# Kernel tuning notes

Measured on AMD Instinct MI355X. Metric: run time of the kernel, lower is better.

## Reference

```python
"""Hybrid decoder residual block (DEPTH layers), Griffin-style parallel gated branches.

Per layer:
  h  = x + RMSNorm_post_mix( MixerBlock( RMSNorm_pre_mix(x) ) )
  out = h + RMSNorm_post_ffn( SwiGLU( RMSNorm_pre_ffn(h) ) )
MixerBlock: one combined input projection whose columns are partitioned into
  [attn q | attn k | attn v | gMLP channel projection (u,v) | gate_attn | gate_gmlp].
  Branch A: causal sliding-window (128) grouped-query attention with ALiBi and
            learned per-head attention sinks, computed in banded 128-blocks.
  Branch B: chunked (128) causal gMLP spatial gating u * (W_s LN(v) + b), one
            lower-triangular 128x128 W_s per channel group.
  Each branch is projected to D_MODEL, merged by per-channel sigmoid gates
  computed from the normalised input, then one output projection.
Inputs: x (BATCH, SEQ, D_MODEL) float32; weights stacked with a leading DEPTH axis.
Output: (BATCH, SEQ, D_MODEL).
"""
import jax, jax.numpy as jnp
from jax import lax
import numpy as np

D_MODEL = 1024
BATCH = 32
SEQ = 2048
DEPTH = 1

EPS = 1e-6
LN_EPS = 1e-5
N_Q_HEADS = 8
N_KV_HEADS = 2
HEAD_DIM = 64
Q_PER_KV = N_Q_HEADS // N_KV_HEADS
ATTN_WIDTH = N_Q_HEADS * HEAD_DIM
KV_WIDTH = N_KV_HEADS * HEAD_DIM
WINDOW = 128
BLOCK = 128
GMLP_GROUPS = 4
GMLP_GROUP_WIDTH = 128
GMLP_WIDTH = GMLP_GROUPS * GMLP_GROUP_WIDTH
CHUNK = 128
D_FF = -(-8 * D_MODEL // (3 * 256)) * 256
IN_WIDTH = ATTN_WIDTH + 2 * KV_WIDTH + 2 * GMLP_WIDTH + 2 * D_MODEL


def rms_norm(x, g):
    xf = x.astype(jnp.float32)
    y = xf * lax.rsqrt(jnp.mean(xf * xf, axis=-1, keepdims=True) + EPS)
    return (y * g.astype(jnp.float32)).astype(x.dtype)


def layer_norm(x, g, b):
    xf = x.astype(jnp.float32)
    mu = jnp.mean(xf, axis=-1, keepdims=True)
    var = jnp.mean(jnp.square(xf - mu), axis=-1, keepdims=True)
    y = (xf - mu) * lax.rsqrt(var + LN_EPS)
    return (y * g.astype(jnp.float32) + b.astype(jnp.float32)).astype(x.dtype)


def alibi_slopes(n_heads):
    return 2.0 ** (-8.0 * jnp.arange(1, n_heads + 1, dtype=jnp.float32) / n_heads)


def banded_sink_attention(q, k, v, sinks):
    """q: (B,S,HQ,HD); k,v: (B,S,HKV,HD); sinks: (HQ,). Returns (B,S,HQ*HD)."""
    B, S = q.shape[0], q.shape[1]
    nb = S // BLOCK
    qb = q.reshape(B, nb, BLOCK, N_KV_HEADS, Q_PER_KV, HEAD_DIM)
    pad = ((0, 0), (BLOCK, 0), (0, 0), (0, 0))
    kp = jnp.pad(k, pad).reshape(B, nb + 1, BLOCK, N_KV_HEADS, HEAD_DIM)
    vp = jnp.pad(v, pad).reshape(B, nb + 1, BLOCK, N_KV_HEADS, HEAD_DIM)
    kb = jnp.concatenate([kp[:, :-1], kp[:, 1:]], axis=2)
    vb = jnp.concatenate([vp[:, :-1], vp[:, 1:]], axis=2)
    scale = HEAD_DIM ** -0.5
    s = jnp.einsum('bnqhgd,bnkhd->bhgnqk', qb, kb).astype(jnp.float32) * scale
    a = jnp.arange(BLOCK)[:, None]
    j = jnp.arange(2 * BLOCK)[None, :]
    rel = BLOCK + a - j
    blk = jnp.arange(nb)[:, None, None]
    s_abs = (blk - 1) * BLOCK + j[None]
    valid = (rel[None] >= 0) & (rel[None] < WINDOW) & (s_abs >= 0)
    slopes = alibi_slopes(N_Q_HEADS).reshape(N_KV_HEADS, Q_PER_KV)
    alibi = -slopes[:, :, None, None, None] * rel.astype(jnp.float32)[None, None, None]
    logits = jnp.where(valid, s + alibi, -1e30)
    sink = sinks.astype(jnp.float32).reshape(N_KV_HEADS, Q_PER_KV)[:, :, None, None]
    m = jnp.maximum(jnp.max(logits, axis=-1), sink)
    p = jnp.exp(logits - m[..., None])
    denom = jnp.sum(p, axis=-1) + jnp.exp(sink - m)
    probs = (p / denom[..., None]).astype(v.dtype)
    o = jnp.einsum('bhgnqk,bnkhd->bnqhgd', probs, vb)
    return o.reshape(B, S, ATTN_WIDTH)


def chunked_spatial_gating(z, ln_g, ln_b, w_s, b_s):
    """z: (B,S,2*GMLP_WIDTH) after GeLU. Returns u * (W_s LN(v) + b), (B,S,GMLP_WIDTH)."""
    B, S = z.shape[0], z.shape[1]
    u, v = jnp.split(z, 2, axis=-1)
    v = layer_norm(v, ln_g, ln_b)
    nc = S // CHUNK
    vc = v.reshape(B, nc, CHUNK, GMLP_GROUPS, GMLP_GROUP_WIDTH)
    causal = jnp.tril(jnp.ones((CHUNK, CHUNK), dtype=w_s.dtype))
    w = w_s * causal[None]
    f = jnp.einsum('gts,bnsgc->bntgc', w, vc) + b_s.T[:, :, None]
    return u * f.reshape(B, S, GMLP_WIDTH)


def mixer_block(xn, w_in, attn_sinks, gmlp_ln_g, gmlp_ln_b, gmlp_w_s, gmlp_b_s,
                w_attn_branch, w_gmlp_branch, w_out):
    B, S = xn.shape[0], xn.shape[1]
    proj = jnp.einsum('bsd,de->bse', xn, w_in)
    splits = np.cumsum([ATTN_WIDTH, KV_WIDTH, KV_WIDTH, 2 * GMLP_WIDTH, D_MODEL])
    q, k, v, zg, g_a, g_b = jnp.split(proj, splits, axis=-1)
    q = q.reshape(B, S, N_Q_HEADS, HEAD_DIM)
    k = k.reshape(B, S, N_KV_HEADS, HEAD_DIM)
    v = v.reshape(B, S, N_KV_HEADS, HEAD_DIM)
    attn = banded_sink_attention(q, k, v, attn_sinks)
    gm = chunked_spatial_gating(jax.nn.gelu(zg, approximate=False),
                                gmlp_ln_g, gmlp_ln_b, gmlp_w_s, gmlp_b_s)
    br_a = jnp.einsum('bse,ed->bsd', attn, w_attn_branch)
    br_b = jnp.einsum('bse,ed->bsd', gm, w_gmlp_branch)
    merged = jax.nn.sigmoid(g_a) * br_a + jax.nn.sigmoid(g_b) * br_b
    return jnp.einsum('bsd,de->bse', merged, w_out)


def swiglu(x, w_gate, w_up, w_down):
    h = jax.nn.silu(jnp.einsum('bsd,df->bsf', x, w_gate)) * jnp.einsum('bsd,df->bsf', x, w_up)
    return jnp.einsum('bsf,fd->bsd', h, w_down)


def setup_inputs(seed: int = 0) -> dict:
    key = jax.random.key(seed)
    ks = jax.random.split(key, 20)
    f32 = jnp.float32

    def nrm(k, shape, scale):
        return jax.random.normal(k, shape, f32) * scale

    def gain(k, n):
        return 1.0 + 0.05 * jax.random.normal(k, (DEPTH, n), f32)

    return {
        "x": jax.random.normal(ks[0], (BATCH, SEQ, D_MODEL), f32),
        "norm_mix_pre": gain(ks[1], D_MODEL),
        "w_in": nrm(ks[2], (DEPTH, D_MODEL, IN_WIDTH), D_MODEL ** -0.5),
        "attn_sinks": nrm(ks[3], (DEPTH, N_Q_HEADS), 0.5),
        "gmlp_ln_g": gain(ks[4], GMLP_WIDTH),
        "gmlp_ln_b": nrm(ks[5], (DEPTH, GMLP_WIDTH), 0.02),
        "gmlp_w_s": nrm(ks[6], (DEPTH, GMLP_GROUPS, CHUNK, CHUNK), CHUNK ** -0.5),
        "gmlp_b_s": 1.0 + 0.1 * jax.random.normal(ks[7], (DEPTH, GMLP_GROUPS, CHUNK), f32),
        "w_attn_branch": nrm(ks[8], (DEPTH, ATTN_WIDTH, D_MODEL), ATTN_WIDTH ** -0.5),
        "w_gmlp_branch": nrm(ks[9], (DEPTH, GMLP_WIDTH, D_MODEL), GMLP_WIDTH ** -0.5),
        "w_out": nrm(ks[10], (DEPTH, D_MODEL, D_MODEL), D_MODEL ** -0.5),
        "norm_mix_post": gain(ks[11], D_MODEL),
        "norm_ffn_pre": gain(ks[12], D_MODEL),
        "w_ffn_gate": nrm(ks[13], (DEPTH, D_MODEL, D_FF), D_MODEL ** -0.5),
        "w_ffn_up": nrm(ks[14], (DEPTH, D_MODEL, D_FF), D_MODEL ** -0.5),
        "w_ffn_down": nrm(ks[15], (DEPTH, D_FF, D_MODEL), D_FF ** -0.5),
        "norm_ffn_post": gain(ks[16], D_MODEL),
    }


def reference(x, norm_mix_pre, w_in, attn_sinks, gmlp_ln_g, gmlp_ln_b, gmlp_w_s, gmlp_b_s,
              w_attn_branch, w_gmlp_branch, w_out, norm_mix_post, norm_ffn_pre,
              w_ffn_gate, w_ffn_up, w_ffn_down, norm_ffn_post):
    h = x
    for l in range(DEPTH):
        xn = rms_norm(h, norm_mix_pre[l])
        mix = mixer_block(xn, w_in[l], attn_sinks[l], gmlp_ln_g[l], gmlp_ln_b[l],
                          gmlp_w_s[l], gmlp_b_s[l], w_attn_branch[l], w_gmlp_branch[l], w_out[l])
        h = h + rms_norm(mix, norm_mix_post[l])
        hn = rms_norm(h, norm_ffn_pre[l])
        ff = swiglu(hn, w_ffn_gate[l], w_ffn_up[l], w_ffn_down[l])
        h = h + rms_norm(ff, norm_ffn_post[l])
    return h
```

## Files before the change

kernel.hip:

```cpp
#include <hip/hip_runtime.h>
#include <hip/hip_cooperative_groups.h>
#include <cstdio>
#include <cstdint>
namespace cg = cooperative_groups;
#ifndef MK_N_LAUNCHES
#define MK_N_LAUNCHES 1
#endif
namespace pg8 {
#define PG8_LAS __attribute__((address_space(3)))
typedef unsigned short bf16_t;
typedef short bf16x8 __attribute__((ext_vector_type(8)));
typedef float f32x4 __attribute__((ext_vector_type(4)));
typedef unsigned u32x4 __attribute__((ext_vector_type(4)));
constexpr int BM = 256, BK = 64, HALF = 128, HTB = HALF * BK * 2  , STAGE_BYTES = 8 * HTB, NXCD = 8, WGM = 8;

__host__ __device__ __forceinline__ int lds_byte(int r, int c) { const int st = (r >> 4) * 2 + (c >> 5), rr = r & 15, cc = c & 31, ob = rr * 64 + cc * 2; return st * 1024 + (ob ^ (((ob >> 9) & 1) << 5)); }
__host__ __device__ __forceinline__ void stage_rc(int b, int& R, int& C) { const int st = b / 1024, sb = b % 1024, swz = sb ^ (((sb >> 9) & 1) << 5); R = (st >> 1) * 16 + swz / 64; C = (st & 1) * 32 + (swz % 64) / 2; }
__host__ __device__ __forceinline__ int perm32(int rho) { const int n = rho >> 4, i = rho & 15; return 8 * (i >> 2) + 4 * n + (i & 3); }

__device__ __forceinline__ int lane_id_opaque() { int l; asm volatile("v_mbcnt_lo_u32_b32 %0, -1, 0\n\tv_mbcnt_hi_u32_b32 %0, -1, %0" : "=v"(l)); return l; }
struct Unit { int pm, pn; };
struct Gemm { const bf16_t* A; const bf16_t* Bt; int M, N, K; };

struct StaticOrder {
// ... 163 lines not shown
        PG8_STAGE(PG8_SB(0, 0), cB, voffB); PG8_STAGE(PG8_SB(0, 1), cB + hstep, voffB); PG8_STAGE(PG8_SA(0, 0), cA, voffA); PG8_STAGE(PG8_SA(0, 1), cA + hstep, voffA);
        if (wr == 1) PG8_BAR;
        PG8_WAIT_V(2); PG8_BAR;
        PG8_STAGE(PG8_SB(1, 0), cB + kstep, voffB); PG8_STAGE(PG8_SA(1, 0), cA + kstep, voffA); PG8_STAGE(PG8_SB(1, 1), cB + hstep + kstep, voffB);
        PG8_WAIT_V(0); PG8_BAR;
    } else {
        PG8_STAGE(PG8_SB(0, 0), cB, voffB); PG8_STAGE(PG8_SA(0, 0), cA, voffA); PG8_STAGE(PG8_SB(0, 1), cB + hstep, voffB); PG8_STAGE(PG8_SA(0, 1), cA + hstep, voffA);
        if (wr == 1) PG8_BAR;
        PG8_WAIT_V(4); PG8_BAR;
        PG8_STAGE(PG8_SB(1, 0), cB + kstep, voffB); PG8_STAGE(PG8_SA(1, 0), cA + kstep, voffA); PG8_STAGE(PG8_SB(1, 1), cB + hstep + kstep, voffB);
        PG8_WAIT_V(6); PG8_BAR;
    }
    for (;;) {
        const bool has_next = S.next(ui + 1, nxt);
        const char* nA = has_next ? (const char*)g.A + (size_t)nxt.pm * tstep : cA; const char* nB = has_next ? (const char*)g.Bt + (size_t)nxt.pn * tstep : cB;
#define PG8_ITER(T, WAITV) do { const int t = (T); \
            const bool last = (t == nt - 2); \
            if constexpr (Epi::MID) { if (t == (nt >> 1)) E.mid(acc, cur, wr, wc, fr, fq); } \
            const char* a1 = cA + (size_t)(t + 1) * kstep; \
            const char* a2 = last ? nA : cA + (size_t)(t + 2) * kstep; const char* b2 = last ? nB : cB + (size_t)(t + 2) * kstep; \
            const char* a3 = a2 + kstep; const char* b3 = b2 + kstep; \
            if (last && has_next) S.a_ready(nxt); \
              \
            PG8_LDB(B0, 0, 0); PG8_LDB(B1, 0, 1); PG8_SCHED; PG8_LDA(At, 0, 0); PG8_STAGE(PG8_SA(1, 1), a1 + hstep, voffA); \
            WAITV; PG8_WAIT_L(0); PG8_BAR; PG8_MMA(0, 0, At, B0); PG8_MMA(0, 1, At, B1); PG8_BAR; PG8_SCHED; \
              \
            PG8_LDA(At, 0, 1); PG8_STAGE(PG8_SB(0, 0), b2, voffB); PG8_STAGE(PG8_SB(0, 1), b2 + hstep, voffB); PG8_STAGE(PG8_SA(0, 0), a2, voffA); \
            WAITV; PG8_WAIT_L(0); PG8_BAR; PG8_MMA(1, 0, At, B0); PG8_MMA(1, 1, At, B1); PG8_BAR; PG8_SCHED; \
              \
            PG8_LDB(B0, 1, 0); PG8_LDB(B1, 1, 1); PG8_SCHED; PG8_LDA(At, 1, 0); PG8_STAGE(PG8_SA(0, 1), a2 + hstep, voffA); \
            PG8_WAIT_V(8); PG8_WAIT_L(0); PG8_BAR; PG8_MMA(0, 0, At, B0); PG8_MMA(0, 1, At, B1); PG8_BAR; PG8_SCHED; \
              \
            PG8_LDA(At, 1, 1); PG8_STAGE(PG8_SB(1, 0), b3, voffB); PG8_STAGE(PG8_SB(1, 1), b3 + hstep, voffB); PG8_STAGE(PG8_SA(1, 0), a3, voffA); \
            PG8_WAIT_V(8); PG8_WAIT_L(0); PG8_BAR; PG8_MMA(1, 0, At, B0); PG8_MMA(1, 1, At, B1); PG8_BAR; PG8_SCHED; } while (0)
        static_assert(SP2, "only the SP2 loop is kept");
        PG8_ITER(0, PG8_WAIT_RLXC());
        for (int tt = 2; tt < nt; tt += 2) { PG8_ITER(tt, PG8_WAIT_V(8)); }
        if constexpr (ALIGN_EPI) { if (wr == 0) PG8_BAR; }
        if constexpr (!Epi::AFTER_DRAIN) { E(acc, cur, wr, wc, fr, fq); S.done(cur); }
        if (!has_next) break;
#pragma unroll
        for (int a = 0; a < 2; ++a)
#pragma unroll
            for (int b = 0; b < 2; ++b)
#pragma unroll
                for (int m = 0; m < 4; ++m)
#pragma unroll
                    for (int n = 0; n < 2; ++n) acc[a][b][m][n] = (f32x4){0.f, 0.f, 0.f, 0.f};
        cur = nxt; cA = nA; cB = nB; ++ui;
        if constexpr (ALIGN_EPI) { if (wr == 1) PG8_BAR; }
    }
    PG8_WAIT_V(0);
    if constexpr (!ALIGN_EPI) { if (wr == 0) PG8_BAR; }
    PG8_BAR;
    if constexpr (Epi::AFTER_DRAIN) { E.fused(acc, cur, wr, wc, fr, fq, lds, wid, lane); S.done(cur); }
#undef PG8_SA
#undef PG8_SB
#undef PG8_STAGE
#undef PG8_LDA
#undef PG8_LDB
#undef PG8_MMA
#undef PG8_WAIT_V
#undef PG8_WAIT_L
#undef PG8_WAIT_RLXC
#undef PG8_ITER
#undef PG8_BAR
#undef PG8_SCHED
}
}

constexpr int NWAVES = 8, NTHR = 512;
constexpr int BATCH = 32, SEQ = 2048, D = 1024, M = BATCH * SEQ;
constexpr int INW = 3840, FF = 2816;
constexpr int C_K = 512, C_V = 640, C_U = 768, C_VG = 1280;
constexpr float EPS = 1e-6f, LN_EPS = 1e-5f, LOG2E = 1.4426950408889634f;
constexpr size_t MiB = 1u << 20;
constexpr size_t WS_WIN = 0;
constexpr size_t WS_WAB = 8 * MiB;
constexpr size_t WS_WOUT = 10 * MiB;
constexpr size_t WS_WGU = 12 * MiB;
constexpr size_t WS_WD = 24 * MiB;
constexpr size_t WS_WSP = 30 * MiB;
constexpr size_t WS_CTL = 31 * MiB + 512 * 1024;
constexpr int CTL_BYTES = 16384, MISC_OFF = 147456 - 64;
constexpr size_t WS_RSTD = 31 * MiB;
constexpr size_t WS_SSQA = 32 * MiB;
constexpr size_t WS_SSQB = 36 * MiB;
constexpr size_t WS_XN = 40 * MiB;
constexpr size_t WS_AG = 168 * MiB;
constexpr size_t WS_MG = 296 * MiB;
constexpr size_t WS_PROJ = 424 * MiB;
constexpr size_t WS_HB16 = WS_PROJ + 352 * MiB;
constexpr size_t WS_END = 904 * MiB;
constexpr int LDS_BYTES = 147456;

#define GAS __attribute__((address_space(1)))
#define LAS __attribute__((address_space(3)))
typedef unsigned short bf16;
typedef unsigned v4u __attribute__((ext_vector_type(4)));
typedef unsigned v2u __attribute__((ext_vector_type(2)));
typedef float f32x4 __attribute__((ext_vector_type(4)));
typedef float f32x16 __attribute__((ext_vector_type(16)));
typedef short bf16x8 __attribute__((ext_vector_type(8)));
typedef short s16x4 __attribute__((ext_vector_type(4)));
using pg8::cvtpk; using pg8::bflo; using pg8::bfhi;
#define LDS_WAIT() asm volatile("s_waitcnt lgkmcnt(0)" ::: "memory")
__device__ __forceinline__ unsigned short f2bf(float f) { return (unsigned short)(cvtpk(f, 0.f) & 0xffffu); }
__device__ __forceinline__ float bf2f(unsigned short h) { return __uint_as_float((unsigned)h << 16); }
__device__ __forceinline__ float wave_sum(float v) {
#pragma unroll
    for (int o = 1; o < 64; o <<= 1) v += __shfl_xor(v, o);
    return v;
}
__device__ __forceinline__ int crow(int r, int hi) { return (r & 3) + 8 * (r >> 2) + 4 * hi; }

struct Frame {
    LAS unsigned char* lds;
    int tid, lane, wave, G, bid;
    const float* in[17]; float* out; unsigned char* ws;
};
__device__ __forceinline__ int rowmap(int mode, int n) { return mode == 0 ? n : (((n >> 7) << 8) + (n & 127) + (mode == 2 ? 128 : 0)); }
__device__ __forceinline__ void p0_transpose_item(const float* W, int N, bf16* WT, int ldk, int koff, int mode, LAS float* scr, int item, int lane, const float* kscale = nullptr) {
    const int nblk = N / 32, kb = item / nblk, nb = item % nblk, k0 = 64 * kb, n0 = 32 * nb;
#pragma unroll 8
    for (int i = 0; i < 32; ++i) { const int kk = 2 * i + (lane >> 5); float w = W[(size_t)(k0 + kk) * N + n0 + (lane & 31)]; if (kscale) w *= kscale[k0 + kk]; scr[kk * 33 + (lane & 31)] = w; }
    LDS_WAIT(); asm volatile("" ::: "memory");
    const int c = lane & 7;
#pragma unroll
    for (int j = 0; j < 4; ++j) { const int n = (lane >> 3) + 8 * j; const LAS float* s = scr + (8 * c) * 33 + n;
        v4u o; o.x = cvtpk(s[0 * 33], s[1 * 33]); o.y = cvtpk(s[2 * 33], s[3 * 33]); o.z = cvtpk(s[4 * 33], s[5 * 33]); o.w = cvtpk(s[6 * 33], s[7 * 33]);
        *(GAS v4u*)(WT + (size_t)rowmap(mode, n0 + n) * ldk + koff + k0 + 8 * c) = o; }
    LDS_WAIT(); asm volatile("" ::: "memory");
}
__device__ __forceinline__ void rms_row_to_bf16(int lane, const float* xrow, float* rstd_out, bf16* orow) {
    const GAS f32x4* xr = (const GAS f32x4*)xrow + lane;
    f32x4 v[4]; float s = 0.f;
#pragma unroll
    for (int j = 0; j < 4; ++j) { v[j] = xr[64 * j]; s += (v[j].x * v[j].x + v[j].y * v[j].y) + (v[j].z * v[j].z + v[j].w * v[j].w); }
    const float rstd = 1.0f / sqrtf(wave_sum(s) * (1.f / D) + EPS);
    if (lane == 0) *rstd_out = rstd;
    GAS v2u* o8 = (GAS v2u*)orow + lane;
#pragma unroll
    for (int j = 0; j < 4; ++j) { v2u w; w.x = cvtpk(v[j].x * rstd, v[j].y * rstd); w.y = cvtpk(v[j].z * rstd, v[j].w * rstd); o8[64 * j] = w; }
}
__device__ __forceinline__ void p0_prologue(Frame& F) {
    LAS float* scr = (LAS float*)(F.lds + F.wave * 16384);
    const int gw = F.bid * NWAVES + F.wave, NGW = F.G * NWAVES;
    unsigned char* ws = F.ws;
    constexpr int I_IN = (1024 / 64) * (INW / 32), I_A = (512 / 64) * (1024 / 32), I_O = (1024 / 64) * (1024 / 32), I_G = (1024 / 64) * (FF / 32), I_D = (FF / 64) * (1024 / 32);
    constexpr int NITEMS = I_IN + 2 * I_A + I_O + 2 * I_G + I_D;
    for (int it = gw; it < NITEMS; it += NGW) {
        int r = it;
        if (r < I_IN) { p0_transpose_item(F.in[2], INW, (bf16*)(ws + WS_WIN), 1024, 0, 0, scr, r, F.lane, F.in[1]); continue; } r -= I_IN;
        if (r < I_A) { p0_transpose_item(F.in[8], 1024, (bf16*)(ws + WS_WAB), 1024, 0, 0, scr, r, F.lane); continue; } r -= I_A;
        if (r < I_A) { p0_transpose_item(F.in[9], 1024, (bf16*)(ws + WS_WAB), 1024, 512, 0, scr, r, F.lane); continue; } r -= I_A;
        if (r < I_O) { p0_transpose_item(F.in[10], 1024, (bf16*)(ws + WS_WOUT), 1024, 0, 0, scr, r, F.lane); continue; } r -= I_O;
        if (r < I_G) { p0_transpose_item(F.in[13], FF, (bf16*)(ws + WS_WGU), 1024, 0, 1, scr, r, F.lane); continue; } r -= I_G;
        if (r < I_G) { p0_transpose_item(F.in[14], FF, (bf16*)(ws + WS_WGU), 1024, 0, 2, scr, r, F.lane); continue; } r -= I_G;
        p0_transpose_item(F.in[15], 1024, (bf16*)(ws + WS_WD), FF, 0, 0, scr, r, F.lane);
    }
    { const float* wsrc = F.in[6]; bf16* wdst = (bf16*)(ws + WS_WSP);
      for (int i = gw * 64 + F.lane; i < 4 * 128 * 128; i += NGW * 64) { const int t = (i >> 7) & 127, s = i & 127; wdst[i] = f2bf(s <= t ? wsrc[i] : 0.f); } }
    bf16* XN = (bf16*)(ws + WS_XN);
    float* RSTD = (float*)(ws + WS_RSTD);
    for (int m = gw; m < M; m += NGW) rms_row_to_bf16(F.lane, F.in[0] + (size_t)m * D, RSTD + m, XN + (size_t)m * D);
}
constexpr int KS_ROW = 144, VT_ROW = 260  , KS_BYTES = 256 * KS_ROW;
__device__ __forceinline__ void attn_unit(Frame& F, const bf16* PROJ, bf16* AG, const float* sinks, int unit) {
    const int tid = F.tid, lane = F.lane, wave = F.wave, lq = lane & 31, hi = lane >> 5;
    const int kvh = unit & 1, n = (unit >> 1) & 15, b = unit >> 5;
    const long T0 = (long)b * SEQ + n * 128;
    LAS unsigned char* Ks = F.lds; LAS unsigned short* VT = (LAS unsigned short*)(F.lds + KS_BYTES);
    const int jstart = (n == 0) ? 128 : 0;
#pragma unroll
    for (int it = 0; it < 4; ++it) { const int id = it * NTHR + tid, key = id >> 3, ch = id & 7;
        if (key >= jstart) { const bf16* src = PROJ + (T0 - 128 + key) * INW + C_K + kvh * 64 + ch * 8;
            const v4u kv = *(const GAS v4u*)src, vv = *(const GAS v4u*)(src + 128);
            *(LAS v4u*)(Ks + key * KS_ROW + ch * 16) = kv;
            LAS unsigned short* vt = VT + (ch * 8) * VT_ROW + key;
            vt[0 * VT_ROW] = (unsigned short)(vv.x & 0xffffu); vt[1 * VT_ROW] = (unsigned short)(vv.x >> 16);
            vt[2 * VT_ROW] = (unsigned short)(vv.y & 0xffffu); vt[3 * VT_ROW] = (unsigned short)(vv.y >> 16);
            vt[4 * VT_ROW] = (unsigned short)(vv.z & 0xffffu); vt[5 * VT_ROW] = (unsigned short)(vv.z >> 16);
            vt[6 * VT_ROW] = (unsigned short)(vv.w & 0xffffu); vt[7 * VT_ROW] = (unsigned short)(vv.w >> 16); } }
    __syncthreads();
#pragma unroll 1
    for (int pass = 0; pass < 2; ++pass) {
        int lqo = lq; asm volatile("" : "+v"(lqo));
        const int g = pass * 2 + (wave >> 2), wq = wave & 3, hq = kvh * 4 + g;
        const float slope2 = __builtin_amdgcn_exp2f(-(float)(hq + 1)) * LOG2E, sink2 = sinks[hq] * LOG2E;
        const bf16* qp = PROJ + (T0 + 32 * wq + lq) * INW + hq * 64 + 8 * hi;
        bf16x8 qf[4];
#pragma unroll
        for (int ds = 0; ds < 4; ++ds) qf[ds] = *(const GAS bf16x8*)(qp + 16 * ds);
        f32x16 S[5];
#pragma unroll
        for (int i = 0; i < 5; ++i) { const int kt = wq + i; const bool skip = (n == 0 && kt < 4);
#pragma unroll
            for (int r = 0; r < 16; ++r) S[i][r] = 0.f;
            if (!skip) {
#pragma unroll
                for (int ds = 0; ds < 4; ++ds) { const bf16x8 kf = *(const LAS bf16x8*)(Ks + (32 * kt + lq) * KS_ROW + (16 * ds + 8 * hi) * 2);
                    S[i] = __builtin_amdgcn_mfma_f32_32x32x16_bf16(kf, qf[ds], S[i], 0, 0, 0); } }
            __builtin_amdgcn_sched_barrier(0); }
        float mx = sink2;
#pragma unroll
        for (int i = 0; i < 5; ++i) { const bool skip = (n == 0 && wq + i < 4);
#pragma unroll
            for (int r = 0; r < 16; ++r) { const int rel = 128 - 32 * i + lqo - crow(r, hi);
                const bool valid = !skip && (i == 0 ? rel <= 127 : (i == 4 ? rel >= 0 : true));
                const float lg = valid ? S[i][r] - slope2 * (float)rel : -1e30f; S[i][r] = lg; mx = fmaxf(mx, lg); } }
        mx = fmaxf(mx, __shfl_xor(mx, 32));
        float sum = 0.f;
#pragma unroll
        for (int i = 0; i < 5; ++i)
#pragma unroll
            for (int r = 0; r < 16; ++r) { const float p = __builtin_amdgcn_exp2f(S[i][r] - mx); S[i][r] = p; sum += p; }
        sum += __shfl_xor(sum, 32); sum += __builtin_amdgcn_exp2f(sink2 - mx);
        const float inv = 1.0f / sum;
        f32x16 O[2];
#pragma unroll
        for (int r = 0; r < 16; ++r) { O[0][r] = 0.f; O[1][r] = 0.f; }
#pragma unroll
        for (int i = 0; i < 5; ++i) { const int kt = wq + i; const bool skip = (n == 0 && kt < 4);
            if (!skip) {
#pragma unroll
                for (int s = 0; s < 2; ++s) {
                    v4u pw; pw.x = cvtpk(S[i][8 * s + 0], S[i][8 * s + 1]); pw.y = cvtpk(S[i][8 * s + 2], S[i][8 * s + 3]); pw.z = cvtpk(S[i][8 * s + 4], S[i][8 * s + 5]); pw.w = cvtpk(S[i][8 * s + 6], S[i][8 * s + 7]);
                    const bf16x8 pf = __builtin_bit_cast(bf16x8, pw);
#pragma unroll
                    for (int dt = 0; dt < 2; ++dt) { const LAS unsigned short* vp = VT + (32 * dt + lq) * VT_ROW + 32 * kt + 16 * s + 4 * hi;
                        const s16x4 lo = *(const LAS s16x4*)vp, h8 = *(const LAS s16x4*)(vp + 8);
                        const bf16x8 vf = __builtin_shufflevector(lo, h8, 0, 1, 2, 3, 4, 5, 6, 7);
                        O[dt] = __builtin_amdgcn_mfma_f32_32x32x16_bf16(vf, pf, O[dt], 0, 0, 0); } } }
            __builtin_amdgcn_sched_barrier(0); }
        bf16* op = AG + (T0 + 32 * wq + lq) * 1024 + hq * 64 + 4 * hi;
#pragma unroll
        for (int dt = 0; dt < 2; ++dt)
#pragma unroll
            for (int j = 0; j < 4; ++j) { v2u w; w.x = cvtpk(O[dt][4 * j] * inv, O[dt][4 * j + 1] * inv); w.y = cvtpk(O[dt][4 * j + 2] * inv, O[dt][4 * j + 3] * inv);
                *(GAS v2u*)(op + 32 * dt + 8 * j) = w; }
    }
    __syncthreads();
}
constexpr int GV_ROW = 132;
__device__ __forceinline__ void gmlp_unit(Frame& F, const bf16* PROJ, bf16* AG, const float* ln_g, const float* ln_b, const bf16* WSP, const float* b_s, int unit) {
    const int lane = F.lane, wave = F.wave, lq = lane & 31, hi = lane >> 5;
    const int n = unit & 15, b = unit >> 4; const long T0 = (long)b * SEQ + n * 128;
    LAS unsigned short* VT = (LAS unsigned short*)F.lds;
    float gch[8], bch[8];
#pragma unroll
    for (int i = 0; i < 8; ++i) { gch[i] = ln_g[lane + 64 * i]; bch[i] = ln_b[lane + 64 * i]; }
#pragma unroll 1
    for (int hb = 0; hb < 2; ++hb) {
        unsigned short raw[8][8];
#pragma unroll
        for (int tk = 0; tk < 8; ++tk) { const bf16* vp = PROJ + (T0 + 16 * wave + 8 * hb + tk) * INW + C_VG + lane;
#pragma unroll
            for (int i = 0; i < 8; ++i) raw[tk][i] = vp[64 * i]; }
#pragma unroll
        for (int tk = 0; tk < 8; ++tk) { const int s = 16 * wave + 8 * hb + tk;
            float x[8]; float sm = 0.f;
#pragma unroll
            for (int i = 0; i < 8; ++i) { x[i] = bf2f(raw[tk][i]); sm += x[i]; }
            const float mean = wave_sum(sm) * (1.f / 512.f); float q = 0.f;
#pragma unroll
            for (int i = 0; i < 8; ++i) { x[i] -= mean; q += x[i] * x[i]; }
            const float rstd = 1.0f / sqrtf(wave_sum(q) * (1.f / 512.f) + LN_EPS);
#pragma unroll
            for (int i = 0; i < 8; ++i) VT[(lane + 64 * i) * GV_ROW + s] = f2bf(x[i] * rstd * gch[i] + bch[i]); } }
    __syncthreads();
    const int g = wave >> 1, cb = g * 128 + 64 * (wave & 1);
    f32x16 acc[2][4];
#pragma unroll
    for (int mt = 0; mt < 2; ++mt)
#pragma unroll
        for (int nt = 0; nt < 4; ++nt)
#pragma unroll
            for (int r = 0; r < 16; ++r) acc[mt][nt][r] = 0.f;
    const bf16* wg = WSP + (size_t)g * 128 * 128 + (size_t)lq * 128 + 8 * hi;
    bf16x8 bcur[4], bnxt[4];
#pragma unroll
    for (int nt = 0; nt < 4; ++nt) { bcur[nt] = *(const GAS bf16x8*)(wg + (size_t)(32 * nt) * 128); bnxt[nt] = bcur[nt]; }
#pragma unroll 1
    for (int ks = 0; ks < 8; ++ks) {
        if (ks < 7) {
#pragma unroll
            for (int nt = 0; nt < 4; ++nt) if (ks + 1 < 2 * (nt + 1)) bnxt[nt] = *(const GAS bf16x8*)(wg + (size_t)(32 * nt) * 128 + 16 * (ks + 1)); }
        bf16x8 af[2];
#pragma unroll
        for (int mt = 0; mt < 2; ++mt) { const LAS unsigned short* ap = VT + (cb + 32 * mt + lq) * GV_ROW + 16 * ks + 8 * hi;
            const s16x4 lo = *(const LAS s16x4*)ap, h8 = *(const LAS s16x4*)(ap + 4); af[mt] = __builtin_shufflevector(lo, h8, 0, 1, 2, 3, 4, 5, 6, 7); }
#pragma unroll
        for (int nt = 0; nt < 4; ++nt) if (ks < 2 * (nt + 1)) {
#pragma unroll
            for (int mt = 0; mt < 2; ++mt) acc[mt][nt] = __builtin_amdgcn_mfma_f32_32x32x16_bf16(af[mt], bcur[nt], acc[mt][nt], 0, 0, 0); }
#pragma unroll
        for (int nt = 0; nt < 4; ++nt) bcur[nt] = bnxt[nt];
    }
#pragma unroll
    for (int nt = 0; nt < 4; ++nt) { const int t = 32 * nt + lq; const float bias = b_s[g * 128 + t];
        const bf16* up = PROJ + (T0 + t) * INW + C_U + cb + 4 * hi; bf16* op = AG + (T0 + t) * 1024 + 512 + cb + 4 * hi;
#pragma unroll
        for (int mt = 0; mt < 2; ++mt)
#pragma unroll
            for (int j = 0; j < 4; ++j) { const v2u uu = *(const GAS v2u*)(up + 32 * mt + 8 * j);
                v2u w; w.x = cvtpk(bflo(uu.x) * (acc[mt][nt][4 * j] + bias), bfhi(uu.x) * (acc[mt][nt][4 * j + 1] + bias));
                w.y = cvtpk(bflo(uu.y) * (acc[mt][nt][4 * j + 2] + bias), bfhi(uu.y) * (acc[mt][nt][4 * j + 3] + bias));
                *(GAS v2u*)(op + 32 * mt + 8 * j) = w; } }
    __syncthreads();
}
__device__ __forceinline__ void unpack8(const v4u mv, f32x4& a, f32x4& b) { a = (f32x4){bflo(mv.x), bfhi(mv.x), bflo(mv.y), bfhi(mv.y)}; b = (f32x4){bflo(mv.z), bfhi(mv.z), bflo(mv.w), bfhi(mv.w)}; }
__device__ __forceinline__ void e1_row(int lane, bf16* xbrow, float rstd_x, const bf16* mixrow, const float* ssq, const float* gpost, const float* gpre, bf16* hrow) {
    float t = (lane < 16) ? ssq[lane] : 0.f; t = wave_sum(t);
    const float rstd = 1.0f / sqrtf(t * (1.f / D) + EPS), rx = 1.0f / rstd_x;
    f32x4 h[2][2]; float s = 0.f;
#pragma unroll
    for (int j = 0; j < 2; ++j) { const int c = 8 * lane + 512 * j; const v4u mv = *(const GAS v4u*)(mixrow + c), xv = *(const GAS v4u*)(xbrow + c);
        const f32x4 g0 = *(const GAS f32x4*)(gpost + c), g1 = *(const GAS f32x4*)(gpost + c + 4);
        f32x4 m0, m1, x0, x1; unpack8(mv, m0, m1); unpack8(xv, x0, x1);
        h[j][0] = x0 * rx + m0 * rstd * g0; h[j][1] = x1 * rx + m1 * rstd * g1;
        *(GAS v4u*)(hrow + c) = pg8::pack8(h[j][0], h[j][1]);
#pragma unroll
        for (int e = 0; e < 4; ++e) s += h[j][0][e] * h[j][0][e] + h[j][1][e] * h[j][1][e]; }
    const float r2 = 1.0f / sqrtf(wave_sum(s) * (1.f / D) + EPS);
#pragma unroll
    for (int j = 0; j < 2; ++j) { const int c = 8 * lane + 512 * j; const f32x4 g0 = *(const GAS f32x4*)(gpre + c), g1 = *(const GAS f32x4*)(gpre + c + 4);
        *(GAS v4u*)(xbrow + c) = pg8::pack8(h[j][0] * r2 * g0, h[j][1] * r2 * g1); }
}
__device__ __forceinline__ void e2_row(int lane, const bf16* ffrow, const float* ssq, const float* gpost, const bf16* hrow, float* orow) {
    float t = (lane < 16) ? ssq[lane] : 0.f; t = wave_sum(t);
    const float rstd = 1.0f / sqrtf(t * (1.f / D) + EPS);
#pragma unroll
    for (int j = 0; j < 2; ++j) { const int c = 8 * lane + 512 * j; const v4u mv = *(const GAS v4u*)(ffrow + c), hv = *(const GAS v4u*)(hrow + c);
        const f32x4 g0 = *(const GAS f32x4*)(gpost + c), g1 = *(const GAS f32x4*)(gpost + c + 4);
        f32x4 m0, m1, x0, x1; unpack8(mv, m0, m1); unpack8(hv, x0, x1);
        *(GAS f32x4*)(orow + c) = x0 + m0 * rstd * g0; *(GAS f32x4*)(orow + c + 4) = x1 + m1 * rstd * g1; }
}
#define XB_TMO      128
#define XB_XCNT(j)  (256  + 64 * (j))
#define XB_XSUB(j)  (1280 + 64 * (j))
#define XB_XGEN(j)  (2304 + 64 * (j))
#define XB_TOP      3328
#define XB_TOPGEN   3392
#define XCD_BAR_WORDS 3456
#define XB_SPIN_CAP (1u << 18)

__device__ __forceinline__ unsigned xb_ld(unsigned* p)              { return __hip_atomic_load(p, __ATOMIC_RELAXED, __HIP_MEMORY_SCOPE_AGENT); }
__device__ __forceinline__ unsigned xb_add(unsigned* p, unsigned v) { return __hip_atomic_fetch_add(p, v, __ATOMIC_RELAXED, __HIP_MEMORY_SCOPE_AGENT); }
__device__ __forceinline__ unsigned xb_xcc_id() { return (unsigned)__builtin_amdgcn_s_getreg((3 << 11) | 20) & 0xFu; }
#define XB_SPIN(cond, bar) do { unsigned _sp = 0; while (cond) { __builtin_amdgcn_s_sleep(1); \
    if ((++_sp & 255u) == 0u) { if (xb_ld(&(bar)[XB_TMO])) break; if (_sp > XB_SPIN_CAP) { atomicAdd(&(bar)[XB_TMO], 1u); break; } } } } while (0)

struct XcdBarrier {
    unsigned* bar; unsigned x;
    volatile LAS unsigned* st;
};

__device__ __forceinline__ XcdBarrier xcd_barrier_post(unsigned* bar, volatile LAS unsigned* st, int wave) {
    XcdBarrier b; b.bar = bar; b.x = xb_xcc_id(); b.st = st;
    if (pg8::lane_id_opaque() == 0 && wave == 0) (void)xb_add(&bar[XB_XCNT(b.x)], 1u);
    return b;
}
__device__ __forceinline__ void xcd_barrier_complete(unsigned* bar, unsigned x, unsigned& nloc, unsigned& nx) {
    const unsigned G = gridDim.x * gridDim.y * gridDim.z;
    unsigned sum, cnt, mine, sp = 0u;
    for (;;) {
        sum = 0u; cnt = 0u; mine = 0u;
#pragma unroll
        for (unsigned j = 0; j < 16; ++j) { const unsigned c = xb_ld(&bar[XB_XCNT(j)]); sum += c; cnt += (c > 0u) ? 1u : 0u; mine = (j == x) ? c : mine; }
        if (sum == G) break;
        __builtin_amdgcn_s_sleep(1);
        if ((++sp & 255u) == 0u) { if (xb_ld(&bar[XB_TMO])) break; if (sp > XB_SPIN_CAP) { atomicAdd(&bar[XB_TMO], 1u); break; } }
    }
    nloc = mine > 0u ? mine : 1u; nx = cnt > 0u ? cnt : 1u;
}

__device__ __forceinline__ void xcd_barrier(const XcdBarrier& b, int wave) {
    asm volatile("s_waitcnt vmcnt(0)" ::: "memory");
    __syncthreads();
    if (pg8::lane_id_opaque() == 0 && wave == 0) {
        unsigned* bar = b.bar;
        __builtin_amdgcn_s_waitcnt(0);
        unsigned nloc = b.st[0], nx = b.st[1];
        if (nloc == 0u) { xcd_barrier_complete(bar, b.x, nloc, nx); b.st[0] = nloc; b.st[1] = nx; }
        const unsigned old = xb_add(&bar[XB_XSUB(b.x)], 1u);
        const unsigned gen = old / nloc;
        if (old + 1u == (gen + 1u) * nloc) {
            __builtin_amdgcn_fence(__ATOMIC_RELEASE, "agent");
            asm volatile("s_waitcnt vmcnt(0)" ::: "memory");
            const unsigned og = xb_add(&bar[XB_TOP], 1u);
            const unsigned tg = og / nx;
            if (og + 1u == (tg + 1u) * nx) xb_add(&bar[XB_TOPGEN], 1u);
            else XB_SPIN(xb_ld(&bar[XB_TOPGEN]) == tg, bar);
            __builtin_amdgcn_fence(__ATOMIC_ACQUIRE, "agent");
            xb_add(&bar[XB_XGEN(b.x)], 1u);
            asm volatile("s_waitcnt vmcnt(0)" ::: "memory");
        } else {
            XB_SPIN(xb_ld(&bar[XB_XGEN(b.x)]) == gen, bar);
            __builtin_amdgcn_fence(__ATOMIC_ACQUIRE, "agent");
            asm volatile("s_waitcnt vmcnt(0)" ::: "memory");
        }
    }
    __syncthreads();
}

constexpr int N_PHASES = 9;
struct Args { const float* in[17]; float* out; unsigned char* ws; int ph_lo, ph_hi; };
__global__ void __launch_bounds__(NTHR, 2) fwd_megakernel(Args args) {
    extern __shared__ __attribute__((aligned(16))) unsigned char lds[];
    cg::grid_group grid = cg::this_grid();
    Frame F;
    F.lds = (LAS unsigned char*)lds;
    F.wave = __builtin_amdgcn_readfirstlane(threadIdx.x >> 6);
#define RETID() do { F.lane = pg8::lane_id_opaque(); F.tid = F.wave * 64 + F.lane; } while (0)
    RETID();
    F.G = gridDim.x; F.bid = blockIdx.x;
    const __attribute__((address_space(4))) char* kargp = (const __attribute__((address_space(4))) char*)__builtin_amdgcn_kernarg_segment_ptr();
#define LAZY_IN(k) (F.in[k] = *(const float* const volatile __attribute__((address_space(4)))*)(kargp + 8 * (k)))
    F.out = args.out; F.ws = args.ws;
    unsigned char* ws = args.ws;
    const int lo = args.ph_lo, hi = args.ph_hi;
    volatile LAS unsigned* MISC = (volatile LAS unsigned*)(F.lds + MISC_OFF);
    if (F.tid < 16) MISC[F.tid] = 0u;
    __syncthreads();
    XcdBarrier bar = xcd_barrier_post((unsigned*)(ws + WS_CTL), MISC, F.wave);
    bf16* W_IN = (bf16*)(ws + WS_WIN); bf16* W_AB = (bf16*)(ws + WS_WAB); bf16* W_OUT = (bf16*)(ws + WS_WOUT); bf16* W_GU = (bf16*)(ws + WS_WGU); bf16* W_D = (bf16*)(ws + WS_WD); bf16* W_SP = (bf16*)(ws + WS_WSP);
    float* SSQA = (float*)(ws + WS_SSQA); float* SSQB = (float*)(ws + WS_SSQB);
    bf16* XN = (bf16*)(ws + WS_XN); bf16* AG = (bf16*)(ws + WS_AG); bf16* MG = (bf16*)(ws + WS_MG); bf16* PROJ = (bf16*)(ws + WS_PROJ);
    bf16* MIX = AG; bf16* FFO = MG; bf16* HB = PROJ; bf16* HN = XN; bf16* HB16 = (bf16*)(ws + WS_HB16);
#define IN(k) (lo <= (k) && (k) < hi)
    if (hi < 0) grid.sync();
#define SEAM(k) do { if (IN(k) && IN((k) + 1)) xcd_barrier(bar, F.wave); else __syncthreads(); RETID(); } while (0)

    if (IN(0)) { LAZY_IN(0); LAZY_IN(1); LAZY_IN(2); LAZY_IN(6); LAZY_IN(8); LAZY_IN(9); LAZY_IN(10); LAZY_IN(13); LAZY_IN(14); LAZY_IN(15); p0_prologue(F); }
    SEAM(0);
    if (IN(1)) { pg8::Gemm g{XN, W_IN, M, INW, D}; pg8::StaticOrder S; S.init(M, INW, F.G, F.bid); pg8::EpiProj E{PROJ};
        pg8::gemm_phase<pg8::EpiProj, pg8::StaticOrder, true, true>(F.lds, g, S, E, F.wave); }
    SEAM(1);
    if (IN(2)) { LAZY_IN(3); LAZY_IN(4); LAZY_IN(5); LAZY_IN(7);
        for (int u = F.bid; u < BATCH * 16 * 2; u += F.G) attn_unit(F, PROJ, AG, F.in[3], u);
        for (int u = F.bid; u < BATCH * 16; u += F.G) gmlp_unit(F, PROJ, AG, F.in[4], F.in[5], W_SP, F.in[7], u);
    }
    SEAM(2);
    if (IN(3)) { pg8::Gemm g{AG, W_AB, M, D, D}; pg8::StaticOrder S; S.init(M, D, F.G, F.bid); pg8::EpiMerge E{PROJ, MG};
        pg8::gemm_phase<pg8::EpiMerge, pg8::StaticOrder, true, true>(F.lds, g, S, E, F.wave); }
    SEAM(3);
    if (IN(4)) { pg8::Gemm g{MG, W_OUT, M, D, D}; pg8::StaticOrder S; S.init(M, D, F.G, F.bid); pg8::EpiSsq E{MIX, SSQA};
        pg8::gemm_phase<pg8::EpiSsq, pg8::StaticOrder, true, true>(F.lds, g, S, E, F.wave); }
    SEAM(4);
    if (IN(5)) { LAZY_IN(11); LAZY_IN(12); const int gw = F.bid * NWAVES + F.wave, NGW = F.G * NWAVES;
        const float* RSTD = (const float*)(ws + WS_RSTD);
        for (int m = gw; m < M; m += NGW) e1_row(F.lane, HN + (size_t)m * D, RSTD[m], MIX + (size_t)m * D, SSQA + (size_t)m * 16, F.in[11], F.in[12], HB16 + (size_t)m * D); }
    SEAM(5);
    if (IN(6)) { pg8::Gemm g{HN, W_GU, M, 2 * FF, D}; pg8::StaticOrder S; S.init(M, 2 * FF, F.G, F.bid); pg8::EpiSwiglu E{HB};
        pg8::gemm_phase<pg8::EpiSwiglu, pg8::StaticOrder, true, true>(F.lds, g, S, E, F.wave); }
    SEAM(6);
    if (IN(7)) { pg8::Gemm g{HB, W_D, M, D, FF}; pg8::StaticOrder S; S.init(M, D, F.G, F.bid); pg8::EpiSsq E{FFO, SSQB};
        pg8::gemm_phase<pg8::EpiSsq, pg8::StaticOrder, true, true>(F.lds, g, S, E, F.wave); }
    SEAM(7);
    if (IN(8)) { LAZY_IN(16); const int gw = F.bid * NWAVES + F.wave, NGW = F.G * NWAVES;
        for (int m = gw; m < M; m += NGW) e2_row(F.lane, FFO + (size_t)m * D, SSQB + (size_t)m * 16, F.in[16], HB16 + (size_t)m * D, F.out + (size_t)m * D); }
#undef IN
#undef SEAM
}

extern "C" void kernel_launch(void* const* d_in, const int* in_sizes, int n_in, void* d_out, int out_size, void* d_ws, size_t ws_size, hipStream_t stream) {
    static int grid = 0;
    if (grid == 0) {
        if (n_in != 17 || out_size != M * D || ws_size < WS_END) { fprintf(stderr, "kernel_launch: unexpected problem: n_in %d out %d ws %zu\n", n_in, out_size, ws_size); grid = -1; return; }
        int dev = 0, cus = 0, per_cu = 0;
        (void)hipGetDevice(&dev); (void)hipDeviceGetAttribute(&cus, hipDeviceAttributeMultiprocessorCount, dev);
        if (hipFuncSetAttribute((const void*)fwd_megakernel, hipFuncAttributeMaxDynamicSharedMemorySize, LDS_BYTES) != hipSuccess) fprintf(stderr, "kernel_launch: hipFuncSetAttribute failed\n");
        if (hipOccupancyMaxActiveBlocksPerMultiprocessor(&per_cu, (const void*)fwd_megakernel, NTHR, LDS_BYTES) != hipSuccess || per_cu < 1) { fprintf(stderr, "kernel_launch: occupancy query says %d\n", per_cu); per_cu = 1; }
        (void)hipGetLastError();
        grid = cus * per_cu;
        fprintf(stderr, "kernel_launch: grid %d (cus %d x %d)\n", grid, cus, per_cu);
    }
    if (grid < 0) return;
    if (hipMemsetAsync((char*)d_ws + WS_CTL, 0, CTL_BYTES, stream) != hipSuccess) { fprintf(stderr, "kernel_launch: hipMemsetAsync failed\n"); return; }
    Args a{};
    for (int i = 0; i < 17; ++i) a.in[i] = (const float*)d_in[i];
    a.out = (float*)d_out; a.ws = (unsigned char*)d_ws;
#if MK_N_LAUNCHES == 1
    a.ph_lo = 0; a.ph_hi = N_PHASES;
    void* kargs[] = {&a};
    hipError_t e = hipLaunchCooperativeKernel((const void*)fwd_megakernel, dim3(grid), dim3(NTHR), kargs, LDS_BYTES, stream);
    if (e != hipSuccess) fprintf(stderr, "kernel_launch: cooperative launch failed: %s (grid %d)\n", hipGetErrorString(e), grid);
#else
    for (int k = 0; k < N_PHASES; ++k) { a.ph_lo = k; a.ph_hi = k + 1;
        hipLaunchKernelGGL(fwd_megakernel, dim3(grid), dim3(NTHR), LDS_BYTES, stream, a);
        const hipError_t le = hipPeekAtLastError(); if (le != hipSuccess) { fprintf(stderr, "kernel_launch: launch %d failed: %s\n", k, hipGetErrorName(le)); break; } }
#endif
}
```

Baseline: 2.210 ms.

## Split megakernel grid into two independent row teams with per-team barriers

When the grid has 256 blocks, the blocks are split into two teams of 128. Each team runs the whole layer pipeline on half the token rows and synchronises only through its own XCD barrier region, so one grid-wide barrier per phase becomes a smaller per-team barrier. The prologue is also split: team 1 transposes the weights while team 0 normalises its rows, and one global barrier then publishes the weights. The two row-wise epilogues now load two rows per iteration before finishing either, to expose more memory-level parallelism. In exchange, each team runs smaller GEMMs (possible tail imbalance), needs extra barrier control memory, and processes the last row twice when the row count is odd.

New measurement: 2.185 ms. Within noise of the previous version (-1.2%).

```diff
diff --git a/kernel.hip b/kernel.hip
--- a/kernel.hip
+++ b/kernel.hip
@@ -269,7 +269,7 @@
 constexpr size_t WS_WD = 24 * MiB;
 constexpr size_t WS_WSP = 30 * MiB;
 constexpr size_t WS_CTL = 31 * MiB + 512 * 1024;
-constexpr int CTL_BYTES = 16384, MISC_OFF = 147456 - 64;
+constexpr int CTL_BYTES = 3 * 16384, BAR_REGION_WORDS = 4096, MISC_OFF = 147456 - 64;
 constexpr size_t WS_RSTD = 31 * MiB;
 constexpr size_t WS_SSQA = 32 * MiB;
 constexpr size_t WS_SSQB = 36 * MiB;
@@ -330,7 +330,7 @@
 #pragma unroll
     for (int j = 0; j < 4; ++j) { v2u w; w.x = cvtpk(v[j].x * rstd, v[j].y * rstd); w.y = cvtpk(v[j].z * rstd, v[j].w * rstd); o8[64 * j] = w; }
 }
-__device__ __forceinline__ void p0_prologue(Frame& F) {
+__device__ __forceinline__ void p0_weights(Frame& F) {
     LAS float* scr = (LAS float*)(F.lds + F.wave * 16384);
     const int gw = F.bid * NWAVES + F.wave, NGW = F.G * NWAVES;
     unsigned char* ws = F.ws;
@@ -348,9 +348,10 @@
     }
     { const float* wsrc = F.in[6]; bf16* wdst = (bf16*)(ws + WS_WSP);
       for (int i = gw * 64 + F.lane; i < 4 * 128 * 128; i += NGW * 64) { const int t = (i >> 7) & 127, s = i & 127; wdst[i] = f2bf(s <= t ? wsrc[i] : 0.f); } }
-    bf16* XN = (bf16*)(ws + WS_XN);
-    float* RSTD = (float*)(ws + WS_RSTD);
-    for (int m = gw; m < M; m += NGW) rms_row_to_bf16(F.lane, F.in[0] + (size_t)m * D, RSTD + m, XN + (size_t)m * D);
+}
+__device__ __forceinline__ void p0_rows(Frame& F, const float* x, float* RSTD, bf16* XN, int MT) {
+    const int gw = F.bid * NWAVES + F.wave, NGW = F.G * NWAVES;
+    for (int m = gw; m < MT; m += NGW) rms_row_to_bf16(F.lane, x + (size_t)m * D, RSTD + m, XN + (size_t)m * D);
 }
 constexpr int KS_ROW = 144, VT_ROW = 260  , KS_BYTES = 256 * KS_ROW;
 __device__ __forceinline__ void attn_unit(Frame& F, const bf16* PROJ, bf16* AG, const float* sinks, int unit) {
@@ -497,14 +498,21 @@
     __syncthreads();
 }
 __device__ __forceinline__ void unpack8(const v4u mv, f32x4& a, f32x4& b) { a = (f32x4){bflo(mv.x), bfhi(mv.x), bflo(mv.y), bfhi(mv.y)}; b = (f32x4){bflo(mv.z), bfhi(mv.z), bflo(mv.w), bfhi(mv.w)}; }
-__device__ __forceinline__ void e1_row(int lane, bf16* xbrow, float rstd_x, const bf16* mixrow, const float* ssq, const float* gpost, const float* gpre, bf16* hrow) {
-    float t = (lane < 16) ? ssq[lane] : 0.f; t = wave_sum(t);
+struct RowIn { v4u a[2], b[2]; float t; };
+__device__ __forceinline__ RowIn row_load(int lane, const bf16* arow, const bf16* brow, const float* ssq) {
+    RowIn r; r.t = (lane < 16) ? ssq[lane] : 0.f;
+#pragma unroll
+    for (int j = 0; j < 2; ++j) { const int c = 8 * lane + 512 * j; r.a[j] = *(const GAS v4u*)(arow + c); r.b[j] = *(const GAS v4u*)(brow + c); }
+    return r;
+}
+__device__ __forceinline__ void e1_finish(int lane, const RowIn& in, bf16* xbrow, float rstd_x, const float* gpost, const float* gpre, bf16* hrow) {
+    const float t = wave_sum(in.t);
     const float rstd = 1.0f / sqrtf(t * (1.f / D) + EPS), rx = 1.0f / rstd_x;
     f32x4 h[2][2]; float s = 0.f;
 #pragma unroll
-    for (int j = 0; j < 2; ++j) { const int c = 8 * lane + 512 * j; const v4u mv = *(const GAS v4u*)(mixrow + c), xv = *(const GAS v4u*)(xbrow + c);
+    for (int j = 0; j < 2; ++j) { const int c = 8 * lane + 512 * j;
         const f32x4 g0 = *(const GAS f32x4*)(gpost + c), g1 = *(const GAS f32x4*)(gpost + c + 4);
-        f32x4 m0, m1, x0, x1; unpack8(mv, m0, m1); unpack8(xv, x0, x1);
+        f32x4 m0, m1, x0, x1; unpack8(in.a[j], m0, m1); unpack8(in.b[j], x0, x1);
         h[j][0] = x0 * rx + m0 * rstd * g0; h[j][1] = x1 * rx + m1 * rstd * g1;
         *(GAS v4u*)(hrow + c) = pg8::pack8(h[j][0], h[j][1]);
 #pragma unroll
@@ -514,13 +522,13 @@
     for (int j = 0; j < 2; ++j) { const int c = 8 * lane + 512 * j; const f32x4 g0 = *(const GAS f32x4*)(gpre + c), g1 = *(const GAS f32x4*)(gpre + c + 4);
         *(GAS v4u*)(xbrow + c) = pg8::pack8(h[j][0] * r2 * g0, h[j][1] * r2 * g1); }
 }
-__device__ __forceinline__ void e2_row(int lane, const bf16* ffrow, const float* ssq, const float* gpost, const bf16* hrow, float* orow) {
-    float t = (lane < 16) ? ssq[lane] : 0.f; t = wave_sum(t);
+__device__ __forceinline__ void e2_finish(int lane, const RowIn& in, const float* gpost, float* orow) {
+    const float t = wave_sum(in.t);
     const float rstd = 1.0f / sqrtf(t * (1.f / D) + EPS);
 #pragma unroll
-    for (int j = 0; j < 2; ++j) { const int c = 8 * lane + 512 * j; const v4u mv = *(const GAS v4u*)(ffrow + c), hv = *(const GAS v4u*)(hrow + c);
+    for (int j = 0; j < 2; ++j) { const int c = 8 * lane + 512 * j;
         const f32x4 g0 = *(const GAS f32x4*)(gpost + c), g1 = *(const GAS f32x4*)(gpost + c + 4);
-        f32x4 m0, m1, x0, x1; unpack8(mv, m0, m1); unpack8(hv, x0, x1);
+        f32x4 m0, m1, x0, x1; unpack8(in.a[j], m0, m1); unpack8(in.b[j], x0, x1);
         *(GAS f32x4*)(orow + c) = x0 + m0 * rstd * g0; *(GAS f32x4*)(orow + c + 4) = x1 + m1 * rstd * g1; }
 }
 #define XB_TMO      128
@@ -539,17 +547,16 @@
     if ((++_sp & 255u) == 0u) { if (xb_ld(&(bar)[XB_TMO])) break; if (_sp > XB_SPIN_CAP) { atomicAdd(&(bar)[XB_TMO], 1u); break; } } } } while (0)
 
 struct XcdBarrier {
-    unsigned* bar; unsigned x;
+    unsigned* bar; unsigned x; unsigned G;
     volatile LAS unsigned* st;
 };
 
-__device__ __forceinline__ XcdBarrier xcd_barrier_post(unsigned* bar, volatile LAS unsigned* st, int wave) {
-    XcdBarrier b; b.bar = bar; b.x = xb_xcc_id(); b.st = st;
+__device__ __forceinline__ XcdBarrier xcd_barrier_post(unsigned* bar, volatile LAS unsigned* st, int wave, unsigned G) {
+    XcdBarrier b; b.bar = bar; b.x = xb_xcc_id(); b.st = st; b.G = G;
     if (pg8::lane_id_opaque() == 0 && wave == 0) (void)xb_add(&bar[XB_XCNT(b.x)], 1u);
     return b;
 }
-__device__ __forceinline__ void xcd_barrier_complete(unsigned* bar, unsigned x, unsigned& nloc, unsigned& nx) {
-    const unsigned G = gridDim.x * gridDim.y * gridDim.z;
+__device__ __forceinline__ void xcd_barrier_complete(unsigned* bar, unsigned x, unsigned& nloc, unsigned& nx, const unsigned G) {
     unsigned sum, cnt, mine, sp = 0u;
     for (;;) {
         sum = 0u; cnt = 0u; mine = 0u;
@@ -569,7 +576,7 @@
         unsigned* bar = b.bar;
         __builtin_amdgcn_s_waitcnt(0);
         unsigned nloc = b.st[0], nx = b.st[1];
-        if (nloc == 0u) { xcd_barrier_complete(bar, b.x, nloc, nx); b.st[0] = nloc; b.st[1] = nx; }
+        if (nloc == 0u) { xcd_barrier_complete(bar, b.x, nloc, nx, b.G); b.st[0] = nloc; b.st[1] = nx; }
         const unsigned old = xb_add(&bar[XB_XSUB(b.x)], 1u);
         const unsigned gen = old / nloc;
         if (old + 1u == (gen + 1u) * nloc) {
@@ -601,7 +608,11 @@
     F.wave = __builtin_amdgcn_readfirstlane(threadIdx.x >> 6);
 #define RETID() do { F.lane = pg8::lane_id_opaque(); F.tid = F.wave * 64 + F.lane; } while (0)
     RETID();
-    F.G = gridDim.x; F.bid = blockIdx.x;
+    const bool two = (gridDim.x == 256);
+    const int team = two ? ((int)(blockIdx.x >> 3) & 1) : 0;
+    const int GT = two ? 128 : (int)gridDim.x, tc = two ? (int)((blockIdx.x & 7) + 8 * (blockIdx.x >> 4)) : (int)blockIdx.x;
+    const int MT = two ? M / 2 : M; const size_t roff = (size_t)team * (size_t)MT;
+    F.G = GT; F.bid = tc;
     const __attribute__((address_space(4))) char* kargp = (const __attribute__((address_space(4))) char*)__builtin_amdgcn_kernarg_segment_ptr();
 #define LAZY_IN(k) (F.in[k] = *(const float* const volatile __attribute__((address_space(4)))*)(kargp + 8 * (k)))
     F.out = args.out; F.ws = args.ws;
@@ -610,43 +621,69 @@
     volatile LAS unsigned* MISC = (volatile LAS unsigned*)(F.lds + MISC_OFF);
     if (F.tid < 16) MISC[F.tid] = 0u;
     __syncthreads();
-    XcdBarrier bar = xcd_barrier_post((unsigned*)(ws + WS_CTL), MISC, F.wave);
-    bf16* W_IN = (bf16*)(ws + WS_WIN); bf16* W_AB = (bf16*)(ws + WS_WAB); bf16* W_OUT = (bf16*)(ws + WS_WOUT); bf16* W_GU = (bf16*)(ws + WS_WGU); bf16* W_D = (bf16*)(ws + WS_WD); bf16* W_SP = (bf16*)(ws + WS_WSP);
-    float* SSQA = (float*)(ws + WS_SSQA); float* SSQB = (float*)(ws + WS_SSQB);
-    bf16* XN = (bf16*)(ws + WS_XN); bf16* AG = (bf16*)(ws + WS_AG); bf16* MG = (bf16*)(ws + WS_MG); bf16* PROJ = (bf16*)(ws + WS_PROJ);
-    bf16* MIX = AG; bf16* FFO = MG; bf16* HB = PROJ; bf16* HN = XN; bf16* HB16 = (bf16*)(ws + WS_HB16);
+    XcdBarrier bar = xcd_barrier_post((unsigned*)(ws + WS_CTL), MISC, F.wave, gridDim.x);
+    XcdBarrier tbar = xcd_barrier_post((unsigned*)(ws + WS_CTL) + (1 + team) * BAR_REGION_WORDS, MISC + 2, F.wave, (unsigned)GT);
+#define W_IN ((bf16*)(ws + WS_WIN))
+#define W_AB ((bf16*)(ws + WS_WAB))
+#define W_OUT ((bf16*)(ws + WS_WOUT))
+#define W_GU ((bf16*)(ws + WS_WGU))
+#define W_D ((bf16*)(ws + WS_WD))
+#define W_SP ((bf16*)(ws + WS_WSP))
+#define SSQA ((float*)(ws + WS_SSQA) + roff * 16)
+#define SSQB ((float*)(ws + WS_SSQB) + roff * 16)
+#define RSTDT ((float*)(ws + WS_RSTD) + roff)
+#define XN ((bf16*)(ws + WS_XN) + roff * D)
+#define AG ((bf16*)(ws + WS_AG) + roff * D)
+#define MG ((bf16*)(ws + WS_MG) + roff * D)
+#define PROJ ((bf16*)(ws + WS_PROJ) + roff * INW)
+#define MIX AG
+#define FFO MG
+#define HN XN
+#define HB PROJ
+#define HB16 (PROJ + (size_t)MT * FF)
+#define OUT (args.out + roff * D)
 #define IN(k) (lo <= (k) && (k) < hi)
     if (hi < 0) grid.sync();
-#define SEAM(k) do { if (IN(k) && IN((k) + 1)) xcd_barrier(bar, F.wave); else __syncthreads(); RETID(); } while (0)
-
-    if (IN(0)) { LAZY_IN(0); LAZY_IN(1); LAZY_IN(2); LAZY_IN(6); LAZY_IN(8); LAZY_IN(9); LAZY_IN(10); LAZY_IN(13); LAZY_IN(14); LAZY_IN(15); p0_prologue(F); }
-    SEAM(0);
-    if (IN(1)) { pg8::Gemm g{XN, W_IN, M, INW, D}; pg8::StaticOrder S; S.init(M, INW, F.G, F.bid); pg8::EpiProj E{PROJ};
+#define SEAM(k) do { if (IN(k) && IN((k) + 1)) xcd_barrier(tbar, F.wave); else __syncthreads(); RETID(); } while (0)
+
+    if (IN(0)) { LAZY_IN(0); LAZY_IN(1); LAZY_IN(2); LAZY_IN(6); LAZY_IN(8); LAZY_IN(9); LAZY_IN(10); LAZY_IN(13); LAZY_IN(14); LAZY_IN(15);
+        if (!two || team == 1) p0_weights(F);
+        if (!two || team == 0) p0_rows(F, F.in[0] + roff * D, RSTDT, XN, MT);
+        xcd_barrier(bar, F.wave); RETID();
+        if (two && team == 1) { p0_rows(F, F.in[0] + roff * D, RSTDT, XN, MT); xcd_barrier(tbar, F.wave); RETID(); } }
+    if (IN(1)) { pg8::Gemm g{XN, W_IN, MT, INW, D}; pg8::StaticOrder S; S.init(MT, INW, F.G, F.bid); pg8::EpiProj E{PROJ};
         pg8::gemm_phase<pg8::EpiProj, pg8::StaticOrder, true, true>(F.lds, g, S, E, F.wave); }
     SEAM(1);
     if (IN(2)) { LAZY_IN(3); LAZY_IN(4); LAZY_IN(5); LAZY_IN(7);
-        for (int u = F.bid; u < BATCH * 16 * 2; u += F.G) attn_unit(F, PROJ, AG, F.in[3], u);
-        for (int u = F.bid; u < BATCH * 16; u += F.G) gmlp_unit(F, PROJ, AG, F.in[4], F.in[5], W_SP, F.in[7], u);
+        for (int u = F.bid; u < MT / 64; u += F.G) attn_unit(F, PROJ, AG, F.in[3], u);
+        for (int u = F.bid; u < MT / 128; u += F.G) gmlp_unit(F, PROJ, AG, F.in[4], F.in[5], W_SP, F.in[7], u);
     }
     SEAM(2);
-    if (IN(3)) { pg8::Gemm g{AG, W_AB, M, D, D}; pg8::StaticOrder S; S.init(M, D, F.G, F.bid); pg8::EpiMerge E{PROJ, MG};
+    if (IN(3)) { pg8::Gemm g{AG, W_AB, MT, D, D}; pg8::StaticOrder S; S.init(MT, D, F.G, F.bid); pg8::EpiMerge E{PROJ, MG};
         pg8::gemm_phase<pg8::EpiMerge, pg8::StaticOrder, true, true>(F.lds, g, S, E, F.wave); }
     SEAM(3);
-    if (IN(4)) { pg8::Gemm g{MG, W_OUT, M, D, D}; pg8::StaticOrder S; S.init(M, D, F.G, F.bid); pg8::EpiSsq E{MIX, SSQA};
+    if (IN(4)) { pg8::Gemm g{MG, W_OUT, MT, D, D}; pg8::StaticOrder S; S.init(MT, D, F.G, F.bid); pg8::EpiSsq E{MIX, SSQA};
         pg8::gemm_phase<pg8::EpiSsq, pg8::StaticOrder, true, true>(F.lds, g, S, E, F.wave); }
     SEAM(4);
     if (IN(5)) { LAZY_IN(11); LAZY_IN(12); const int gw = F.bid * NWAVES + F.wave, NGW = F.G * NWAVES;
-        const float* RSTD = (const float*)(ws + WS_RSTD);
-        for (int m = gw; m < M; m += NGW) e1_row(F.lane, HN + (size_t)m * D, RSTD[m], MIX + (size_t)m * D, SSQA + (size_t)m * 16, F.in[11], F.in[12], HB16 + (size_t)m * D); }
+        const float* RSTD = RSTDT;
+        for (int m = gw; m < MT; m += 2 * NGW) { const int m2 = (m + NGW < MT) ? m + NGW : m;
+            const RowIn ra = row_load(F.lane, MIX + (size_t)m * D, HN + (size_t)m * D, SSQA + (size_t)m * 16), rb = row_load(F.lane, MIX + (size_t)m2 * D, HN + (size_t)m2 * D, SSQA + (size_t)m2 * 16);
+            const float rxa = RSTD[m], rxb = RSTD[m2];
+            e1_finish(F.lane, ra, HN + (size_t)m * D, rxa, F.in[11], F.in[12], HB16 + (size_t)m * D);
+            e1_finish(F.lane, rb, HN + (size_t)m2 * D, rxb, F.in[11], F.in[12], HB16 + (size_t)m2 * D); } }
     SEAM(5);
-    if (IN(6)) { pg8::Gemm g{HN, W_GU, M, 2 * FF, D}; pg8::StaticOrder S; S.init(M, 2 * FF, F.G, F.bid); pg8::EpiSwiglu E{HB};
+    if (IN(6)) { pg8::Gemm g{HN, W_GU, MT, 2 * FF, D}; pg8::StaticOrder S; S.init(MT, 2 * FF, F.G, F.bid); pg8::EpiSwiglu E{HB};
         pg8::gemm_phase<pg8::EpiSwiglu, pg8::StaticOrder, true, true>(F.lds, g, S, E, F.wave); }
     SEAM(6);
-    if (IN(7)) { pg8::Gemm g{HB, W_D, M, D, FF}; pg8::StaticOrder S; S.init(M, D, F.G, F.bid); pg8::EpiSsq E{FFO, SSQB};
+    if (IN(7)) { pg8::Gemm g{HB, W_D, MT, D, FF}; pg8::StaticOrder S; S.init(MT, D, F.G, F.bid); pg8::EpiSsq E{FFO, SSQB};
         pg8::gemm_phase<pg8::EpiSsq, pg8::StaticOrder, true, true>(F.lds, g, S, E, F.wave); }
     SEAM(7);
     if (IN(8)) { LAZY_IN(16); const int gw = F.bid * NWAVES + F.wave, NGW = F.G * NWAVES;
-        for (int m = gw; m < M; m += NGW) e2_row(F.lane, FFO + (size_t)m * D, SSQB + (size_t)m * 16, F.in[16], HB16 + (size_t)m * D, F.out + (size_t)m * D); }
+        for (int m = gw; m < MT; m += 2 * NGW) { const int m2 = (m + NGW < MT) ? m + NGW : m;
+            const RowIn ra = row_load(F.lane, FFO + (size_t)m * D, HB16 + (size_t)m * D, SSQB + (size_t)m * 16), rb = row_load(F.lane, FFO + (size_t)m2 * D, HB16 + (size_t)m2 * D, SSQB + (size_t)m2 * 16);
+            e2_finish(F.lane, ra, F.in[16], OUT + (size_t)m * D);
+            e2_finish(F.lane, rb, F.in[16], OUT + (size_t)m2 * D); } }
 #undef IN
 #undef SEAM
 }
```
